# Kernel optimization log

Hardware: AMD Instinct MI355X
Metric: run time of the kernel (lower is better)

## Reference

```python
import math
import jax
import jax.numpy as jnp
from jax import lax
import numpy as np

D_MODEL = 1024
BATCH = 16
SEQ = 4096
DEPTH = 4

CTX_LEN = 256
GRID_W = 64
D_MIX = D_MODEL
GROUP_W = D_MIX // 4
H_A = 4
HKV_A = 2
G_A = H_A // HKV_A
DH_A = GROUP_W // H_A
WINDOW = 128
BLK = 128
HY_W = GROUP_W
HY_ORDER = 2
HY_SHORT = 3
HY_BANDS = 16
HY_EMB = 1 + 2 * HY_BANDS
HY_HID = 64
HY_TARGET = 1e-2
HY_FAST = 0.3
HY_SLOW = 1.5
H_C = 4
DH_C = GROUP_W // H_C
CHUNK_C = 64
H_D = 4
DH_D = GROUP_W // (2 * H_D)
N_EXPERTS = 16
EC_CAPACITY = 2
D_EXPERT = D_MODEL
ROPE_BASE = 10000.0
EPS = 1e-6
NEG = -1e30
IN_SPLITS = (H_A * DH_A, HKV_A * DH_A, HKV_A * DH_A,
             3 * HY_W,
             H_C * DH_C, H_C * DH_C, H_C * DH_C, H_C * DH_C,
             4 * H_C,
             2 * H_D * DH_D, 2 * H_D * DH_D, 2 * H_D * DH_D)
IN_WIDTH = sum(IN_SPLITS)


def _rms(x, g):
    xf = x.astype(jnp.float32)
    y = xf * lax.rsqrt(jnp.mean(xf * xf, axis=-1, keepdims=True) + EPS)
    return y.astype(x.dtype) * g.astype(x.dtype)


def _split_cols(p):
    return jnp.split(p, np.cumsum(IN_SPLITS)[:-1].tolist(), axis=-1)


def _axial_tables(T, dh):
    rows = T // GRID_W
    r = jnp.broadcast_to(jnp.arange(rows, dtype=jnp.float32)[:, None], (rows, GRID_W)).reshape(T)
    col = jnp.broadcast_to(jnp.arange(GRID_W, dtype=jnp.float32)[None, :], (rows, GRID_W)).reshape(T)
    nf = dh // 4
    inv = ROPE_BASE ** (-jnp.arange(nf, dtype=jnp.float32) / nf)
    ang = jnp.stack([r[:, None] * inv, col[:, None] * inv], axis=1)
    return jnp.cos(ang), jnp.sin(ang)


def _rope2d(x, cos, sin):
    nf = x.shape[-1] // 4
    xr = x.reshape(*x.shape[:-1], 2, 2, nf)
    bshape = (x.shape[1],) + (1,) * (x.ndim - 3) + (2, nf)
    c = cos.reshape(bshape).astype(x.dtype)
    s = sin.reshape(bshape).astype(x.dtype)
    a, b = xr[..., 0, :], xr[..., 1, :]
    return jnp.stack([a * c - b * s, b * c + a * s], axis=-2).reshape(x.shape)


def _sink_softmax(s, sink):
    m = jnp.maximum(jnp.max(s, axis=-1, keepdims=True), sink)
    p = jnp.exp(s - m)
    return p / (jnp.sum(p, axis=-1, keepdims=True) + jnp.exp(sink - m))


def _window_gqa(qc, kc, vc, ql, kl, vl, q_gain, k_gain, sink, cos, sin, ctx_out):
    B, T = ql.shape[:2]
    S = kc.shape[1]
    nb = T // BLK
    scale = DH_A ** -0.5
    sink_hg = sink.astype(jnp.float32).reshape(HKV_A, G_A, 1, 1)
    kc = _rms(kc.reshape(B, S, HKV_A, DH_A), k_gain)
    vc = vc.reshape(B, S, HKV_A, DH_A)
    ql = _rope2d(_rms(ql.reshape(B, T, H_A, DH_A), q_gain), cos, sin)
    kl = _rope2d(_rms(kl.reshape(B, T, HKV_A, DH_A), k_gain), cos, sin)
    qb = ql.reshape(B, nb, BLK, HKV_A, G_A, DH_A)

    def windows(t):
        tp = jnp.pad(t, ((0, 0), (BLK, BLK), (0, 0), (0, 0))).reshape(B, nb + 2, BLK, HKV_A, DH_A)
        return jnp.concatenate([tp[:, :-2], tp[:, 1:-1], tp[:, 2:]], axis=2)

    kw = windows(kl)
    vw = windows(vl.reshape(B, T, HKV_A, DH_A))
    kpos = jnp.arange(-BLK, T + BLK).reshape(nb + 2, BLK)
    kpos = jnp.concatenate([kpos[:-2], kpos[1:-1], kpos[2:]], axis=1)
    qpos = jnp.arange(T).reshape(nb, BLK)
    valid = ((jnp.abs(qpos[:, :, None] - kpos[:, None, :]) <= WINDOW)
             & (kpos >= 0)[:, None, :] & (kpos < T)[:, None, :])
    s_loc = jnp.einsum('bnqhgd,bnkhd->bnhgqk', qb, kw).astype(jnp.float32) * scale
    s_loc = jnp.where(valid[None, :, None, None], s_loc, NEG)
    s_ctx = jnp.einsum('bnqhgd,bkhd->bnhgqk', qb, kc).astype(jnp.float32) * scale
    p = _sink_softmax(jnp.concatenate([s_loc, s_ctx], axis=-1), sink_hg).astype(vl.dtype)
    nk = 3 * BLK
    ol = (jnp.einsum('bnhgqk,bnkhd->bnqhgd', p[..., :nk], vw)
          + jnp.einsum('bnhgqk,bkhd->bnqhgd', p[..., nk:], vc)).reshape(B, T, H_A * DH_A)
    oc = None
    if ctx_out:
        qcg = _rms(qc.reshape(B, S, H_A, DH_A), q_gain).reshape(B, S, HKV_A, G_A, DH_A)
        sc = jnp.einsum('bqhgd,bkhd->bhgqk', qcg, kc).astype(jnp.float32) * scale
        pc = _sink_softmax(sc, sink_hg).astype(vc.dtype)
        oc = jnp.einsum('bhgqk,bkhd->bqhgd', pc, vc).reshape(B, S, H_A * DH_A)
    return oc, ol


def _hyena_spectra(L, fw1, fb1, freq, fw2, fb2, fw3):
    f32 = jnp.float32
    t = jnp.linspace(0.0, 1.0, L, dtype=f32)[:, None]
    w = 2.0 * math.pi * jnp.arange(L, dtype=f32)[:, None] / L
    bands = jnp.linspace(1e-4, HY_BANDS - 1, HY_BANDS, dtype=f32)
    z = jnp.concatenate([t, jnp.cos(bands * w), -jnp.sin(bands * w)], axis=-1)
    fr = freq.astype(f32)
    h = jnp.sin(fr * (z @ fw1.astype(f32) + fb1.astype(f32)))
    h = jnp.sin(fr * (h @ fw2.astype(f32) + fb2.astype(f32)))
    h = (h @ fw3.astype(f32)).reshape(L, 2, HY_ORDER, HY_W)
    deltas = jnp.abs(jnp.linspace(math.log(HY_TARGET) / HY_SLOW, math.log(HY_TARGET) / HY_FAST, HY_W, dtype=f32))
    h = h * jnp.exp(-t * deltas)[:, None, None, :]
    two_sided = jnp.concatenate([h[:, 0], jnp.zeros((1, HY_ORDER, HY_W), f32), jnp.flip(h[1:, 1], axis=0)], axis=0)
    two_sided = two_sided * lax.rsqrt(jnp.sum(two_sided * two_sided, axis=0, keepdims=True) + EPS)
    return jnp.fft.rfft(two_sided, axis=0)


def _fftconv(z, spec, bias):
    L = z.shape[1]
    zf = z.astype(jnp.float32)
    y = jnp.fft.irfft(jnp.fft.rfft(zf, n=2 * L, axis=1) * spec, n=2 * L, axis=1)[:, :L]
    return (y + zf * bias.astype(jnp.float32)).astype(z.dtype)


def _hyena_mixer(uc, ul, conv_w, fw1, fb1, freq, fw2, fb2, fw3, bias, ctx_out):
    def run(u):
        L = u.shape[1]
        up = jnp.pad(u, ((0, 0), (1, 1), (0, 0)))
        u = conv_w[0] * up[:, 0:L] + conv_w[1] * up[:, 1:L + 1] + conv_w[2] * up[:, 2:L + 2]
        v, x1, x2 = jnp.split(u, 3, axis=-1)
        spec = _hyena_spectra(L, fw1, fb1, freq, fw2, fb2, fw3)
        z = v
        for n, gate in enumerate((x1, x2)):
            z = gate * _fftconv(z, spec[:, n], bias[n])
        return z
    return (run(uc) if ctx_out else None), run(ul)


def _mlstm_scan(q, k, v, ig, lf, state, emit):
    B, H, T, d = q.shape
    nc = T // CHUNK_C

    def chunks(t):
        return jnp.moveaxis(t.reshape(B, H, nc, CHUNK_C, *t.shape[3:]), 2, 0)

    tril = jnp.tril(jnp.ones((CHUNK_C, CHUNK_C), dtype=bool))

    def step(carry, xs):
        C, n, m = carry
        qc, kc, vc, ic, fc = xs
        b = jnp.cumsum(fc, axis=-1)
        g_end = b[..., -1:] - b + ic
        m_new = jnp.maximum(b[..., -1] + m, jnp.max(g_end, axis=-1))
        w_prev = jnp.exp(b[..., -1] + m - m_new)
        w_tok = jnp.exp(g_end - m_new[..., None])
        C_new = w_prev[..., None, None] * C + jnp.einsum('bhs,bhse,bhsk->bhek', w_tok, vc, kc)
        n_new = w_prev[..., None] * n + jnp.einsum('bhs,bhsk->bhk', w_tok, kc)
        if not emit:
            return (C_new, n_new, m_new), None
        logw = jnp.where(tril, b[..., :, None] - b[..., None, :] + ic[..., None, :], NEG)
        inter = b + m[..., None]
        m_t = jnp.maximum(inter, jnp.max(logw, axis=-1))
        w_in = jnp.exp(inter - m_t)
        s = jnp.einsum('bhtk,bhsk->bhts', qc, kc) * jnp.exp(logw - m_t[..., None])
        num = w_in[..., None] * jnp.einsum('bhek,bhtk->bhte', C, qc) + jnp.einsum('bhts,bhse->bhte', s, vc)
        den = w_in * jnp.einsum('bhk,bhtk->bht', n, qc) + jnp.sum(s, axis=-1)
        h = num / jnp.maximum(jnp.abs(den), jnp.exp(-m_t))[..., None]
        return (C_new, n_new, m_new), h

    carry, hs = lax.scan(step, state, tuple(chunks(t) for t in (q, k, v, ig, lf)))
    if not emit:
        return None, carry
    return jnp.moveaxis(hs, 0, 2).reshape(B, H, T, d), carry


def _mlstm_mixer(pc, pl, b_gate, norm_gain, ctx_out):
    f32 = jnp.float32

    def prep(q, k, v, g):
        B, L = q.shape[:2]

        def heads(t):
            return jnp.swapaxes(t.reshape(B, L, H_C, DH_C), 1, 2).astype(f32)

        gates = jnp.moveaxis(g.reshape(B, L, 4, H_C).astype(f32) + b_gate.astype(f32), 1, -1)
        return heads(q), heads(k) * DH_C ** -0.5, heads(v), gates

    qc, kc, vc, oc_pre, gc = pc
    ql, kl, vl, ol_pre, gl = pl
    Qc, Kc, Vc, Gc = prep(qc, kc, vc, gc)
    Ql, Kl, Vl, Gl = prep(ql, kl, vl, gl)
    B = ql.shape[0]
    s0 = (jnp.zeros((B, H_C, DH_C, DH_C), f32), jnp.zeros((B, H_C, DH_C), f32), jnp.zeros((B, H_C), f32))
    lsig = jax.nn.log_sigmoid

    def flip(t):
        return jnp.flip(t, axis=2)

    hcf, sf = _mlstm_scan(Qc, Kc, Vc, Gc[:, 0], lsig(Gc[:, 2]), s0, ctx_out)
    hlf, _ = _mlstm_scan(Ql, Kl, Vl, Gl[:, 0], lsig(Gl[:, 2]), sf, True)
    hcb, sb = _mlstm_scan(flip(Qc), flip(Kc), flip(Vc), flip(Gc[:, 1]), flip(lsig(Gc[:, 3])), s0, ctx_out)
    hlb, _ = _mlstm_scan(flip(Ql), flip(Kl), flip(Vl), flip(Gl[:, 1]), flip(lsig(Gl[:, 3])), sb, True)

    def out(h, o_pre):
        B_, L = o_pre.shape[:2]
        h = jnp.swapaxes(h, 1, 2)
        o = jax.nn.sigmoid(o_pre.reshape(B_, L, H_C, DH_C).astype(f32))
        return (o * _rms(h, norm_gain)).astype(o_pre.dtype).reshape(B_, L, H_C * DH_C)

    yl = out(hlf + flip(hlb), ol_pre)
    yc = out(hcf + flip(hcb), oc_pre) if ctx_out else None
    return yc, yl


def _diff_attn(qc, kc, vc, ql, kl, vl, q_gain, k_gain, lq1, lk1, lq2, lk2, sub_gain, lam_init, cos, sin, ctx_out):
    B, T = ql.shape[:2]
    S = kc.shape[1]
    nb = T // BLK
    scale = DH_D ** -0.5
    f32 = jnp.float32
    lam = (jnp.exp(jnp.sum(lq1.astype(f32) * lk1.astype(f32)))
           - jnp.exp(jnp.sum(lq2.astype(f32) * lk2.astype(f32))) + lam_init)
    kc = _rms(kc.reshape(B, S, H_D, 2, DH_D), k_gain)
    vc = vc.reshape(B, S, H_D, 2 * DH_D)
    ql = _rope2d(_rms(ql.reshape(B, T, H_D, 2, DH_D), q_gain), cos, sin)
    kl = _rope2d(_rms(kl.reshape(B, T, H_D, 2, DH_D), k_gain), cos, sin)
    k_all = jnp.concatenate([kl, kc], axis=1)
    v_all = jnp.concatenate([vl.reshape(B, T, H_D, 2 * DH_D), vc], axis=1)

    def attend(q, k, v):
        s = jnp.einsum('bqhcd,bkhcd->bhcqk', q, k).astype(f32) * scale
        p = jax.nn.softmax(s, axis=-1)
        a = (p[:, :, 0] - lam * p[:, :, 1]).astype(v.dtype)
        return jnp.einsum('bhqk,bkhe->bqhe', a, v)

    def post(o):
# ... rest of the reference not shown
```

## Files before the change

### kernel.hip

```cpp
#include <hip/hip_runtime.h>
#include <stdint.h>
#include <stdio.h>

typedef unsigned short bf16_t;
typedef short bf16x8 __attribute__((ext_vector_type(8)));
typedef short s16x4 __attribute__((ext_vector_type(4)));
typedef float f32x4 __attribute__((ext_vector_type(4)));
typedef float f32x16 __attribute__((ext_vector_type(16)));
typedef unsigned u32x4 __attribute__((ext_vector_type(4)));
typedef unsigned u32x2 __attribute__((ext_vector_type(2)));
#define LAS __attribute__((address_space(3)))

#define NB 16
#define TL 4096
#define TCX 256
#define DM 1024
#define NROWL 65536
#define NROWC 4096
#define NROW 69632
#define PW 2304
#define INW 3088
#define NEXP 16
#define CAPL 512
#define CAPC 32
#define SLOTS_E 8704
#define NSLOT 139264
#define DEPTH 4
#define NTHR 512
#define LDS_BYTES 155648
#define EPSF 1e-6f
#define LOG2E 1.4426950408889634f

constexpr size_t al256(size_t x) { return (x + 255) & ~size_t(255); }
constexpr size_t WS_BAR   = 0;
constexpr size_t WS_MOD   = al256(WS_BAR + 16384);
constexpr size_t MOD_BYTES = al256((size_t)17 * 6144 * 4);
constexpr size_t WS_HID2L = al256(WS_MOD + 2 * MOD_BYTES);
constexpr size_t WS_HID2C = al256(WS_HID2L + (size_t)4096 * 64 * 4);
constexpr size_t WS_GATES = al256(WS_HID2C + (size_t)256 * 64 * 4);
constexpr size_t WS_AFF   = al256(WS_GATES + (size_t)NROW * 16 * 4);
constexpr size_t WS_SROW  = al256(WS_AFF + (size_t)NROW * 16 * 4);
constexpr size_t WS_SGATE = al256(WS_SROW + (size_t)NSLOT * 4);
constexpr size_t WS_INV   = al256(WS_SGATE + (size_t)NSLOT * 4);
constexpr size_t WS_MLS   = al256(WS_INV + (size_t)NROW * 16 * 4);
constexpr size_t WS_FBUF  = al256(WS_MLS + (size_t)128 * 68 * 4 * 4);
constexpr size_t WS_ROPE  = al256(WS_FBUF + (size_t)256 * 8256 * 2);
constexpr size_t WS_CTX   = al256(WS_ROPE + (size_t)64 * 24 * 8);
constexpr size_t WS_U     = al256(WS_CTX + (size_t)NROWC * DM * 4);
constexpr size_t WS_WOUT  = al256(WS_U + (size_t)(NROW + 3072) * DM * 2);
constexpr size_t WS_WGU   = al256(WS_WOUT + (size_t)DM * DM * 2);
constexpr size_t WS_WD    = al256(WS_WGU + (size_t)NEXP * 2048 * DM * 2);
constexpr size_t WS_P     = al256(WS_WD + (size_t)NEXP * DM * DM * 2);
constexpr size_t WS_UT    = al256(WS_P + (size_t)NROW * PW * 2);
constexpr size_t WS_XE    = al256(WS_UT + (size_t)768 * NROW * 2);
constexpr size_t WS_END   = al256(WS_XE + (size_t)NSLOT * DM * 2);
constexpr size_t WS_HID   = WS_P;
constexpr size_t WS_MLA   = WS_XE;
constexpr size_t WS_MLN   = al256(WS_MLA + (size_t)128 * 68 * 4096 * 2);
constexpr size_t WS_YT    = al256(WS_MLN + (size_t)128 * 68 * 64 * 4);
static_assert(WS_YT + (size_t)256 * NROW * 2 <= WS_END, "alias overflow");
static_assert((size_t)NSLOT * DM * 2 <= (size_t)NROW * PW * 2, "hid alias overflow");

struct Params {
    const float* in[34];
    float* out;
    unsigned char* ws;
};
enum { I_X = 0, I_C, I_CTX, I_CCTX, I_WADA, I_BADA, I_N1G, I_N2G, I_WIN, I_BGATE, I_AQN, I_AKN, I_ASINK, I_HYCONV, I_FW1, I_FB1, I_FREQ, I_FW2, I_FB2, I_FW3,
       I_HYBIAS, I_MLNORM, I_DQN, I_DKN, I_LQ1, I_LK1, I_LQ2, I_LK2, I_DSUB, I_WOUT, I_WROUTER, I_WEG, I_WEU, I_WED };

__device__ __forceinline__ int my_tid() { int t = threadIdx.x; asm volatile("" : "+v"(t)); return t; }
#define GAS __attribute__((address_space(1)))
__device__ __forceinline__ unsigned char* launder_ws(unsigned char* q) { GAS unsigned char* g = (GAS unsigned char*)q; asm volatile("" : "+s"(g)); return (unsigned char*)g; }
#define CAS __attribute__((address_space(4)))
__device__ __forceinline__ const float* pin_ptr(int i) { const CAS char* ka = (const CAS char*)__builtin_amdgcn_kernarg_segment_ptr(); asm volatile("" : "+s"(ka));
    const GAS float* g = *(const GAS float* const CAS*)(ka + 8 * i); return (const float*)g; }
#define PIN(i) pin_ptr(i)
#define POUT() ((float*)pin_ptr(34))
__device__ __forceinline__ float bf2f(bf16_t v) { return __uint_as_float((unsigned)v << 16); }
__device__ __forceinline__ bf16_t f2bf(float f) { unsigned u = __float_as_uint(f); u += 0x7fffu + ((u >> 16) & 1u); return (bf16_t)(u >> 16); }
__device__ __forceinline__ unsigned pack_bf16(float lo, float hi) { return (unsigned)f2bf(lo) | ((unsigned)f2bf(hi) << 16); }
__device__ __forceinline__ float bflo(unsigned w) { return __uint_as_float(w << 16); }
__device__ __forceinline__ float bfhi(unsigned w) { return __uint_as_float(w & 0xffff0000u); }
template <int CTRL> __device__ __forceinline__ float dpp_get(float v) { return __int_as_float(__builtin_amdgcn_update_dpp(0, __float_as_int(v), CTRL, 0xf, 0xf, true)); }
#define DPP_XOR1 0xB1
#define DPP_XOR2 0x4E
#define DPP_HMIRROR 0x141
#define DPP_MIRROR 0x140
#define DPP_ROR8 0x128
__device__ __forceinline__ float wave_sum(float v) {
    v += dpp_get<DPP_XOR1>(v); v += dpp_get<DPP_XOR2>(v); v += dpp_get<DPP_HMIRROR>(v); v += dpp_get<DPP_MIRROR>(v);
    const int iv = __float_as_int(v);
    return (__int_as_float(__builtin_amdgcn_readlane(iv, 0)) + __int_as_float(__builtin_amdgcn_readlane(iv, 16))) + (__int_as_float(__builtin_amdgcn_readlane(iv, 32)) + __int_as_float(__builtin_amdgcn_readlane(iv, 48)));
// ... 360 lines not shown
        for (int ai = 0; ai < 2; ++ai)
#pragma unroll
            for (int m = 0; m < 4; ++m) { bf16_t* rowp = base + (size_t)(row0 + ai * 128 + m * 16) * ldc + col0;
#pragma unroll
                for (int bj = 0; bj < 2; ++bj) { const f32x4 v0 = acc[ai][bj][m][0], v1 = acc[ai][bj][m][1];
                    u32x4 w; w.x = pg8::cvt_pk_bf16(v0[0], v0[1]); w.y = pg8::cvt_pk_bf16(v0[2], v0[3]); w.z = pg8::cvt_pk_bf16(v1[0], v1[1]); w.w = pg8::cvt_pk_bf16(v1[2], v1[3]);
                    *(u32x4*)(rowp + bj * 128) = w; } }
    } };
__device__ __forceinline__ float silu_mul(float g, float u) { return g * u * __builtin_amdgcn_rcpf(1.0f + fast_exp2(-g * LOG2E)); }
struct EpiGU { static constexpr bool PERM = true; bf16_t* HID;
    __device__ __forceinline__ void operator()(const f32x4 (&acc)[2][2][4][2], const Unit& u, int wr, int wc, int fr, int fq) const {
        const int row0 = u.pm * 256 + wr * 64 + fr, col0 = (u.pn & 7) * 128 + wc * 32 + 8 * fq;
#pragma unroll
        for (int ai = 0; ai < 2; ++ai)
#pragma unroll
            for (int m = 0; m < 4; ++m) { bf16_t* rowp = HID + (size_t)(row0 + ai * 128 + m * 16) * DM + col0;
                const f32x4 g0 = acc[ai][0][m][0], g1 = acc[ai][0][m][1], u0 = acc[ai][1][m][0], u1 = acc[ai][1][m][1];
                u32x4 w; w.x = pg8::cvt_pk_bf16(silu_mul(g0[0], u0[0]), silu_mul(g0[1], u0[1])); w.y = pg8::cvt_pk_bf16(silu_mul(g0[2], u0[2]), silu_mul(g0[3], u0[3]));
                w.z = pg8::cvt_pk_bf16(silu_mul(g1[0], u1[0]), silu_mul(g1[1], u1[1])); w.w = pg8::cvt_pk_bf16(silu_mul(g1[2], u1[2]), silu_mul(g1[3], u1[3]));
                *(u32x4*)rowp = w; }
    } };
struct EpiDown { static constexpr bool PERM = true; bf16_t* Y; const float* sgate;
    __device__ __forceinline__ void operator()(const f32x4 (&acc)[2][2][4][2], const Unit& u, int wr, int wc, int fr, int fq) const {
        const int row0 = u.pm * 256 + wr * 64 + fr, col0 = (u.pn & 3) * 256 + wc * 32 + 8 * fq;
#pragma unroll
        for (int ai = 0; ai < 2; ++ai)
#pragma unroll
            for (int m = 0; m < 4; ++m) { const int r = row0 + ai * 128 + m * 16; const float gt = sgate[r]; bf16_t* rowp = Y + (size_t)r * DM + col0;
#pragma unroll
                for (int bj = 0; bj < 2; ++bj) { const f32x4 v0 = acc[ai][bj][m][0] * gt, v1 = acc[ai][bj][m][1] * gt;
                    u32x4 w; w.x = pg8::cvt_pk_bf16(v0[0], v0[1]); w.y = pg8::cvt_pk_bf16(v0[2], v0[3]); w.z = pg8::cvt_pk_bf16(v1[0], v1[1]); w.w = pg8::cvt_pk_bf16(v1[2], v1[3]);
                    *(u32x4*)(rowp + bj * 128) = w; } }
    } };
struct EpiOut { static constexpr bool PERM = false; const float* srcL; const float* srcC; float* dstL; float* dstC; const float* MOD;
    __device__ __forceinline__ void operator()(const f32x4 (&acc)[2][2][4][2], const Unit& u, int wr, int wc, int fr, int fq) const {
        const float* src; float* dst; const float* gt; int rbase;
        if (u.pm < 256) { src = srcL; dst = dstL; rbase = u.pm * 256; gt = MOD + (size_t)(u.pm >> 4) * 6144 + 2048; }
        else { src = srcC; dst = dstC; rbase = (u.pm - 256) * 256; gt = MOD + (size_t)16 * 6144 + 2048; }
        const int row0 = rbase + wr * 64 + fr, col0 = u.pn * 256 + wc * 32 + 4 * fq;
        f32x4 gv[2][2];
#pragma unroll
        for (int bj = 0; bj < 2; ++bj)
#pragma unroll
            for (int n = 0; n < 2; ++n) gv[bj][n] = *(const f32x4*)(gt + col0 + bj * 128 + n * 16);
#pragma unroll
        for (int ai = 0; ai < 2; ++ai)
#pragma unroll
            for (int m = 0; m < 4; ++m) { const size_t off = (size_t)(row0 + ai * 128 + m * 16) * DM + col0;
#pragma unroll
                for (int bj = 0; bj < 2; ++bj)
#pragma unroll
                    for (int n = 0; n < 2; ++n) { const f32x4 s = *(const f32x4*)(src + off + bj * 128 + n * 16);
                        *(f32x4*)(dst + off + bj * 128 + n * 16) = s + gv[bj][n] * acc[ai][bj][m][n]; } }
    } };

__device__ __forceinline__ f32x16 mma32(const bf16_t* A, int lda, const bf16_t* Bt, int ldb, int K, f32x16 acc, int lane) {
    const int r = lane & 31, h = lane >> 5;
    const bf16_t* ap = A + r * lda + 8 * h; const bf16_t* bp = Bt + r * ldb + 8 * h;
    for (int k = 0; k < K; k += 16) {
        const bf16x8 a = *(const bf16x8*)(ap + k); const bf16x8 b = *(const bf16x8*)(bp + k);
        acc = __builtin_amdgcn_mfma_f32_32x32x16_bf16(a, b, acc, 0, 0, 0);
    }
    return acc;
}
#define CROW(reg, lane) (((reg) & 3) + 8 * ((reg) >> 2) + 4 * ((lane) >> 5))
typedef short v4i16_t __attribute__((ext_vector_type(4)));
__device__ __forceinline__ s16x4 tr_read(const LAS unsigned char* ptr) { return __builtin_bit_cast(s16x4, __builtin_amdgcn_ds_read_tr16_b64_v4i16((LAS v4i16_t*)ptr)); }
struct TrDesc { const float* src; bf16_t* dst; int src_ld, src_col0, k0, n0; };
__device__ __forceinline__ void tr_load(const TrDesc& d, int t, float4 (&v)[2]) {
#pragma unroll
    for (int p = 0; p < 2; ++p) { const int j = (t >> 4) + 32 * p; v[p] = *(const float4*)(d.src + (size_t)(d.k0 + j) * d.src_ld + d.src_col0 + (t & 15) * 4); }
}
__device__ __forceinline__ void tr_store(unsigned char* smem, const TrDesc& d, int t, const float4 (&v)[2]) {
    float* tile = (float*)smem;
#pragma unroll
    for (int p = 0; p < 2; ++p) { const int j = (t >> 4) + 32 * p; float* q = tile + j * 65 + (t & 15) * 4; q[0] = v[p].x; q[1] = v[p].y; q[2] = v[p].z; q[3] = v[p].w; }
    __syncthreads();
    { const int i = t >> 3, kc = (t & 7) * 8;
      u32x4 w;
      w.x = pack_bf16(tile[(kc + 0) * 65 + i], tile[(kc + 1) * 65 + i]); w.y = pack_bf16(tile[(kc + 2) * 65 + i], tile[(kc + 3) * 65 + i]);
      w.z = pack_bf16(tile[(kc + 4) * 65 + i], tile[(kc + 5) * 65 + i]); w.w = pack_bf16(tile[(kc + 6) * 65 + i], tile[(kc + 7) * 65 + i]);
      *(u32x4*)(d.dst + (size_t)(d.n0 + i) * DM + d.k0 + kc) = w; }
    __syncthreads();
}

template <int PART>
// ... 82 lines not shown
                else { const int bi = (j - 1) & 15; const float band = 1e-4f + (float)bi * ((15.0f - 1e-4f) / 15.0f); const float w = 6.283185307179586f * (float)lag / (float)L; const float a = band * w;
                       v = (j <= 16) ? cosf(a) : -sinf(a); }
                zf[li * 36 + j] = v; }
            __syncthreads();
            const float* fw1 = PIN(I_FW1) + (size_t)l * 33 * 64; const float* fb1 = PIN(I_FB1) + l * 64; const float* fr = PIN(I_FREQ) + l * 64;
            const float* fw2 = PIN(I_FW2) + (size_t)l * 64 * 64; const float* fb2 = PIN(I_FB2) + l * 64;
            float a = fb1[j];
#pragma unroll 3
            for (int i = 0; i < 33; ++i) a += zf[li * 36 + i] * fw1[i * 64 + j];
            h1s[li * 64 + j] = sinf(fr[j] * a);
            __syncthreads();
            float a2 = fb2[j];
#pragma unroll 4
            for (int i = 0; i < 64; ++i) a2 += h1s[li * 64 + i] * fw2[i * 64 + j];
            float* H2 = (float*)(ws + (isc ? WS_HID2C : WS_HID2L));
            H2[(size_t)lag * 64 + j] = sinf(fr[j] * a2);
            __syncthreads();
        }
    }
}

template <int WHICH>
__device__ __forceinline__ void phase_norm(const Params& p, int l, unsigned char* smem) {
    unsigned char* ws = launder_ws(p.ws);
    const int tid = my_tid(), lane = tid & 63, wave = tid >> 6;
    float* Wg = (float*)smem;
    for (int idx = tid; idx < 16384; idx += NTHR) { const int k = idx >> 4, j = idx & 15;
        Wg[j * 1024 + k] = (WHICH == 1) ? PIN(I_WIN)[(size_t)l * DM * INW + (size_t)k * INW + 2304 + j] : PIN(I_WROUTER)[(size_t)l * DM * 16 + k * 16 + j]; }
    __syncthreads();
    const float* gain = PIN(WHICH == 1 ? I_N1G : I_N2G) + (size_t)l * DM;
    const float* MOD = (const float*)(ws + WS_MOD + (size_t)(l & 1) * MOD_BYTES);
    bf16_t* U = (bf16_t*)(ws + WS_U);
    float* outv = (float*)(ws + (WHICH == 1 ? WS_GATES : WS_AFF));
    const float* xl = (WHICH == 1 && l == 0) ? PIN(I_X) : POUT();
    const float* xc = (WHICH == 1 && l == 0) ? PIN(I_CTX) : (const float*)(ws + WS_CTX);
    const int rstride = gridDim.x * 8;
    float4 cur[4];
    { const int row = blockIdx.x * 8 + wave; const float* src = row < NROWL ? xl + (size_t)row * DM : xc + (size_t)(row - NROWL) * DM;
#pragma unroll
      for (int i = 0; i < 4; ++i) cur[i] = *(const float4*)(src + 256 * i + 4 * lane); }
    const int nrows = (WHICH == 2 && l == DEPTH - 1) ? NROWL : NROW;
    for (int row = blockIdx.x * 8 + wave; row < nrows; row += rstride) {
        float4 nxt[4];
        { const int r2 = row + rstride < nrows ? row + rstride : row; const float* s2 = r2 < NROWL ? xl + (size_t)r2 * DM : xc + (size_t)(r2 - NROWL) * DM;
#pragma unroll
          for (int i = 0; i < 4; ++i) nxt[i] = *(const float4*)(s2 + 256 * i + 4 * lane); }
        const float* mod = MOD + (size_t)(row < NROWL ? (row >> 12) : 16) * 6144 + (WHICH == 1 ? 0 : 3072);
        float ss = 0.f;
#pragma unroll
        for (int i = 0; i < 4; ++i) ss += cur[i].x * cur[i].x + cur[i].y * cur[i].y + cur[i].z * cur[i].z + cur[i].w * cur[i].w;
        ss = wave_sum(ss);
        const float inv = rsqrtf(ss * (1.0f / 1024.0f) + EPSF);
        float part[16];
#pragma unroll
        for (int j = 0; j < 16; ++j) part[j] = 0.f;
#pragma unroll
        for (int i = 0; i < 4; ++i) { const int k = 256 * i + 4 * lane;
            const float4 v = cur[i];
            const float4 g = *(const float4*)(gain + k), sh = *(const float4*)(mod + k), sc = *(const float4*)(mod + 1024 + k);
            float4 h; h.x = v.x * inv * g.x * (1.f + sc.x) + sh.x; h.y = v.y * inv * g.y * (1.f + sc.y) + sh.y; h.z = v.z * inv * g.z * (1.f + sc.z) + sh.z; h.w = v.w * inv * g.w * (1.f + sc.w) + sh.w;
            u32x2 w; w.x = pack_bf16(h.x, h.y); w.y = pack_bf16(h.z, h.w);
            *(u32x2*)(U + (size_t)row * DM + k) = w;
#pragma unroll
            for (int j = 0; j < 16; ++j) { const float4 wv = *(const float4*)(Wg + j * 1024 + k); part[j] += h.x * wv.x + h.y * wv.y + h.z * wv.z + h.w * wv.w; }
            asm volatile("" ::: "memory"); }
#pragma unroll
        for (int i = 0; i < 4; ++i) cur[i] = nxt[i];
        float v1 = reduce16_transpose(part, lane);
        const int jx = ((lane >> 5) & 1) * 8 + ((lane >> 4) & 1) * 4 + ((lane >> 3) & 1) * 2 + ((lane >> 2) & 1);
        float val = v1;
        if (WHICH == 2) { const float mx = wave_max(v1); const float e = expf(v1 - mx); const float sum = wave_sum(e) * 0.25f; val = e / sum; }
        if ((lane & 3) == 0) outv[(size_t)row * 16 + jx] = val;
    }
    __syncthreads();
}

__device__ __forceinline__ void phase_prep(const Params& p, int l, unsigned char* smem) {
    unsigned char* ws = launder_ws(p.ws);
    const int tid = my_tid(), lane = tid & 63, wave = tid >> 6;
// ... 101 lines not shown
                if (k > T) pos = pg++; else if (k == T) { if (pe < need) pos = totg + pe; ++pe; }
                if (pos >= 0) { const int s = slotbase + pos; const int row = rowbase + i; SROW[s] = row; SGATE[s] = __uint_as_float(k); INV[(size_t)row * 16 + e] = s; } } }
        __syncthreads();
    }
}

__device__ __forceinline__ void phase_gather(const Params& p) {
    unsigned char* ws = launder_ws(p.ws);
    const int lane = my_tid() & 63, wave = my_tid() >> 6;
    const int* SROW = (const int*)(ws + WS_SROW);
    const bf16_t* U = (const bf16_t*)(ws + WS_U); bf16_t* XE = (bf16_t*)(ws + WS_XE);
    for (int s = blockIdx.x * 8 + wave; s < NSLOT; s += gridDim.x * 8) {
        const int row = SROW[s];
        const u32x4* src = (const u32x4*)(U + (size_t)row * DM); u32x4* dst = (u32x4*)(XE + (size_t)s * DM);
        const u32x4 a = src[lane], b = src[64 + lane];
        dst[lane] = a; dst[64 + lane] = b;
    }
}

template <bool NEXT>
__device__ __forceinline__ void phase_combine(const Params& p, int l, unsigned char* smem) {
    unsigned char* ws = launder_ws(p.ws);
    const int tid = my_tid(), lane = tid & 63, wave = tid >> 6;
    int* INV = (int*)(ws + WS_INV);
    const bf16_t* YS = (const bf16_t*)(ws + WS_XE);
    const float* MODc = (const float*)(ws + WS_MOD + (size_t)(l & 1) * MOD_BYTES);
    const float* MODn = (const float*)(ws + WS_MOD + (size_t)((l + 1) & 1) * MOD_BYTES);
    float* Wg = (float*)smem;
    bf16_t* U = (bf16_t*)(ws + WS_U); float* GT = (float*)(ws + WS_GATES);
    const float* gain = PIN(I_N1G) + (size_t)(NEXT ? l + 1 : 0) * DM;
    if (NEXT) { for (int idx = tid; idx < 16384; idx += NTHR) { const int k = idx >> 4, j = idx & 15; Wg[j * 1024 + k] = PIN(I_WIN)[(size_t)(l + 1) * DM * INW + (size_t)k * INW + 2304 + j]; }
        __syncthreads(); }
    const int rstride = gridDim.x * 8;
    float* ctxres = (float*)(ws + WS_CTX); float* outp = POUT();
    int myinv; float4 xc4[4];
    { const int row = blockIdx.x * 8 + wave; myinv = INV[(size_t)row * 16 + (lane & 15)];
      const float* x = row < NROWL ? outp + (size_t)row * DM : ctxres + (size_t)(row - NROWL) * DM;
#pragma unroll
      for (int i = 0; i < 4; ++i) xc4[i] = *(const float4*)(x + 256 * i + 4 * lane); }
    const int nrows = NEXT ? NROW : NROWL;
    for (int row = blockIdx.x * 8 + wave; row < nrows; row += rstride) {
        int ninv; float4 xn4[4];
        { const int r2 = row + rstride < nrows ? row + rstride : row; ninv = INV[(size_t)r2 * 16 + (lane & 15)];
          const float* x2 = r2 < NROWL ? outp + (size_t)r2 * DM : ctxres + (size_t)(r2 - NROWL) * DM;
#pragma unroll
          for (int i = 0; i < 4; ++i) xn4[i] = *(const float4*)(x2 + 256 * i + 4 * lane); }
        float acc[16];
#pragma unroll
        for (int j = 0; j < 16; ++j) acc[j] = 0.f;
        {
            unsigned msk = (unsigned)(__ballot(myinv >= 0 && lane < 16)) & 0xffffu;
            if (msk) {
                const int e0 = __ffs(msk) - 1; msk &= msk - 1;
                const int s0 = __shfl(myinv, e0);
                const bool two = msk != 0u; int s1 = s0;
                if (two) { const int e1 = __ffs(msk) - 1; msk &= msk - 1; s1 = __shfl(myinv, e1); }
                u32x2 w0[4], w1[4];
#pragma unroll
                for (int i = 0; i < 4; ++i) { w0[i] = *(const u32x2*)(YS + (size_t)s0 * DM + 256 * i + 4 * lane); w1[i] = *(const u32x2*)(YS + (size_t)s1 * DM + 256 * i + 4 * lane); }
                const float f1 = two ? 1.0f : 0.0f;
#pragma unroll
                for (int i = 0; i < 4; ++i) { acc[4 * i + 0] = bflo(w0[i].x) + f1 * bflo(w1[i].x); acc[4 * i + 1] = bfhi(w0[i].x) + f1 * bfhi(w1[i].x);
                    acc[4 * i + 2] = bflo(w0[i].y) + f1 * bflo(w1[i].y); acc[4 * i + 3] = bfhi(w0[i].y) + f1 * bfhi(w1[i].y); }
                while (msk) { const int e = __ffs(msk) - 1; msk &= msk - 1; const int s = __shfl(myinv, e);
#pragma unroll
                    for (int i = 0; i < 4; ++i) { const u32x2 w = *(const u32x2*)(YS + (size_t)s * DM + 256 * i + 4 * lane);
                        acc[4 * i + 0] += bflo(w.x); acc[4 * i + 1] += bfhi(w.x); acc[4 * i + 2] += bflo(w.y); acc[4 * i + 3] += bfhi(w.y); } }
            }
        }
        if (lane < 16) INV[(size_t)row * 16 + lane] = -1;
        float* x = row < NROWL ? outp + (size_t)row * DM : ctxres + (size_t)(row - NROWL) * DM;
        const int mrow = row < NROWL ? (row >> 12) : 16;
        const float* gt = MODc + (size_t)mrow * 6144 + 5120;
        float ss = 0.f;
#pragma unroll
        for (int i = 0; i < 4; ++i) { const int k = 256 * i + 4 * lane;
            float4 xv = xc4[i]; const float4 g = *(const float4*)(gt + k);
            xv.x += g.x * acc[4 * i + 0]; xv.y += g.y * acc[4 * i + 1]; xv.z += g.z * acc[4 * i + 2]; xv.w += g.w * acc[4 * i + 3];
            *(float4*)(x + k) = xv;
            acc[4 * i + 0] = xv.x; acc[4 * i + 1] = xv.y; acc[4 * i + 2] = xv.z; acc[4 * i + 3] = xv.w;
            ss += xv.x * xv.x + xv.y * xv.y + xv.z * xv.z + xv.w * xv.w; }
        myinv = ninv;
#pragma unroll
        for (int i = 0; i < 4; ++i) xc4[i] = xn4[i];
        if (NEXT) {
            ss = wave_sum(ss);
            const float inv = rsqrtf(ss * (1.0f / 1024.0f) + EPSF);
            const float* mod = MODn + (size_t)mrow * 6144;
            float part[16];
#pragma unroll
            for (int j = 0; j < 16; ++j) part[j] = 0.f;
#pragma unroll
            for (int i = 0; i < 4; ++i) { const int k = 256 * i + 4 * lane;
                const float4 g = *(const float4*)(gain + k), sh = *(const float4*)(mod + k), sc = *(const float4*)(mod + 1024 + k);
                float4 h; h.x = acc[4 * i + 0] * inv * g.x * (1.f + sc.x) + sh.x; h.y = acc[4 * i + 1] * inv * g.y * (1.f + sc.y) + sh.y; h.z = acc[4 * i + 2] * inv * g.z * (1.f + sc.z) + sh.z; h.w = acc[4 * i + 3] * inv * g.w * (1.f + sc.w) + sh.w;
                u32x2 w; w.x = pack_bf16(h.x, h.y); w.y = pack_bf16(h.z, h.w);
                *(u32x2*)(U + (size_t)row * DM + k) = w;
#pragma unroll
                for (int j = 0; j < 16; ++j) { const float4 wv = *(const float4*)(Wg + j * 1024 + k); part[j] += h.x * wv.x + h.y * wv.y + h.z * wv.z + h.w * wv.w; }
                asm volatile("" ::: "memory"); }
            const float v1 = reduce16_transpose(part, lane);
            const int jx = ((lane >> 5) & 1) * 8 + ((lane >> 4) & 1) * 4 + ((lane >> 3) & 1) * 2 + ((lane >> 2) & 1);
            if ((lane & 3) == 0) GT[(size_t)row * 16 + jx] = v1;
        }
    }
    __syncthreads();
}
struct AttnItem { int qrow0, qpos0, qcol, kcol, vcol, ycol; int nt0, krow0, kpos0, masked; int nt1, krow1; float M2, sink2, lam, postscale; const float* subgain; };
#define FA_LD 72

template <int NC>
__device__ __forceinline__ void fattn_item(const bf16_t* __restrict__ P, bf16_t* __restrict__ Y, const AttnItem& it, unsigned char* smem) {
// ... 702 lines not shown
__global__ void __launch_bounds__(NTHR, 2) trunk_fwd(Params p) {
    unsigned char* smem = smem_raw;
    volatile LAS unsigned* xbw = (volatile LAS unsigned*)(smem_raw + LDS_BYTES - 16);
    if (threadIdx.x == 0) { xbw[0] = 0u; xbw[1] = 0u; xbw[2] = 0u; xbw[3] = 0u; }
    __syncthreads();
    (void)xcd_barrier_post((unsigned*)(p.ws + WS_BAR), xbw);
    unsigned char* ws = p.ws;
    LAS unsigned char* lds = (LAS unsigned char*)smem_raw;
    const int G = gridDim.x, c = blockIdx.x;
    phase_W<0>(p, 0, smem);
    XBAR();
    phase_norm<1>(p, 0, smem);
    XBAR();
    for (int l = 0; l < DEPTH; ++l) {
        const bool last = (l == DEPTH - 1);
        REP(10) {   pg8::Gemm g; g.A = (const bf16_t*)(ws + WS_U); g.Bt = (const bf16_t*)(ws + WS_U); g.M = 0; g.N = 0; g.K = DM;
            InProjOrder S{G, c}; EpiInProj E{(bf16_t*)(ws + WS_P), (bf16_t*)(ws + WS_UT), PIN(I_DQN) + l * 32, PIN(I_DKN) + l * 32, (const float2*)(ws + WS_ROPE) + 64 * 16};
            pg8::gemm_phase(lds, g, S, E); }
        XBAR();
        phase_prep(p, l, smem);
        XBAR();
        REP(0) phase_hyena(p, l, smem);
        REP(1) phase_attnD(p, l, smem);
        REP(2) phase_attnA(p, l, smem);
        REP(3) phase_ml_local(p, l, smem);
        XBAR();
        phase_ml_scan(p);
        REP(9) phase_hy_transpose(p, l, smem);
        XBAR();
        REP(4) phase_ml_out(p, l, smem);
        XBAR();
        {   pg8::Gemm g; g.A = (const bf16_t*)(ws + WS_U); g.Bt = (const bf16_t*)(ws + WS_WOUT); g.M = 0; g.N = 0; g.K = DM;
            OutProjOrder S{G, c, last ? 256 : 272};
            EpiOut E{l == 0 ? p.in[I_X] : p.out, l == 0 ? p.in[I_CTX] : (const float*)(ws + WS_CTX), p.out, (float*)(ws + WS_CTX), (const float*)(ws + WS_MOD + (size_t)(l & 1) * MOD_BYTES)};
            pg8::gemm_phase(lds, g, S, E); }
        XBAR();
        REP(6) phase_norm<2>(p, l, smem);
        XBAR();
        REP(7) phase_topk(p, l, smem);
        XBAR();
        REP(11) {   pg8::Gemm g; g.A = (const bf16_t*)(ws + WS_U); g.Bt = (const bf16_t*)(ws + WS_WGU); g.M = 0; g.N = 0; g.K = DM;
            GateUpOrder S{G, c, last ? 32 : 34}; EpiGU E{(bf16_t*)(ws + WS_HID)};
            pg8::gemm_phase_gather(lds, g, S, E, (const int*)(ws + WS_SROW)); }
        XBAR();
        REP(12) {   pg8::Gemm g; g.A = (const bf16_t*)(ws + WS_HID); g.Bt = (const bf16_t*)(ws + WS_WD); g.M = 0; g.N = 0; g.K = DM;
            DownOrder S{G, c, last ? 32 : 34}; EpiDown E{(bf16_t*)(ws + WS_XE), (const float*)(ws + WS_SGATE)};
            pg8::gemm_phase(lds, g, S, E); }
        REP(5) if (l + 1 < DEPTH) phase_W<2>(p, l + 1, smem);
        XBAR();
        if (l + 1 < DEPTH) { REP(14) phase_combine<true>(p, l, smem); REP(5) phase_W<1>(p, l + 1, smem); XBAR(); }
        else phase_combine<false>(p, l, smem);
    }
}

extern "C" void kernel_launch(void* const* d_in, const int* in_sizes, int n_in, void* d_out, int out_size, void* d_ws, size_t ws_size, hipStream_t stream) {
    static int grid = 0;
    if (grid == 0) {
        if (n_in != 34 || out_size != NROWL * DM || ws_size < WS_END) { fprintf(stderr, "kernel_launch: unexpected shapes (n_in %d out %d ws %zu need %zu)\n", n_in, out_size, ws_size, (size_t)WS_END); grid = -1; return; }
        int dev = 0, cus = 0;
        if (hipGetDevice(&dev) != hipSuccess || hipDeviceGetAttribute(&cus, hipDeviceAttributeMultiprocessorCount, dev) != hipSuccess) { grid = -1; return; }
        if (hipFuncSetAttribute((const void*)trunk_fwd, hipFuncAttributeMaxDynamicSharedMemorySize, LDS_BYTES) != hipSuccess) { fprintf(stderr, "kernel_launch: hipFuncSetAttribute failed\n"); grid = -1; return; }
        int per_cu = 0;
        if (hipOccupancyMaxActiveBlocksPerMultiprocessor(&per_cu, (const void*)trunk_fwd, NTHR, LDS_BYTES) != hipSuccess || per_cu < 1) { fprintf(stderr, "kernel_launch: occupancy query says %d\n", per_cu); }
        (void)hipGetLastError();
        grid = cus;
        if (grid > 256) grid = 256;
        grid &= ~7;
// ... 9 lines not shown
```

Baseline: 13.85 ms.

## Keep intermediate residual stream in bf16 workspace instead of fp32

Adds a bf16 residual buffer for latent and context rows. The out-projection epilogue, the norm phases and the expert combine phase now read and write this buffer, so fp32 residual traffic through the output and context arrays is roughly halved. Only the final combine writes fp32 to the output. The epilogue switches to the permuted column layout so each lane writes 8 contiguous bf16 values. The cost is accuracy: the residual is rounded to bf16 after every update across the layers.

```diff
diff --git a/kernel.hip b/kernel.hip
--- a/kernel.hip
+++ b/kernel.hip
@@ -53,12 +53,13 @@
 constexpr size_t WS_P     = al256(WS_WD + (size_t)NEXP * DM * DM * 2);
 constexpr size_t WS_UT    = al256(WS_P + (size_t)NROW * PW * 2);
 constexpr size_t WS_XE    = al256(WS_UT + (size_t)768 * NROW * 2);
-constexpr size_t WS_END   = al256(WS_XE + (size_t)NSLOT * DM * 2);
+constexpr size_t WS_XB    = al256(WS_XE + (size_t)NSLOT * DM * 2);
+constexpr size_t WS_END   = al256(WS_XB + (size_t)NROW * DM * 2);
 constexpr size_t WS_HID   = WS_P;
 constexpr size_t WS_MLA   = WS_XE;
 constexpr size_t WS_MLN   = al256(WS_MLA + (size_t)128 * 68 * 4096 * 2);
 constexpr size_t WS_YT    = al256(WS_MLN + (size_t)128 * 68 * 64 * 4);
-static_assert(WS_YT + (size_t)256 * NROW * 2 <= WS_END, "alias overflow");
+static_assert(WS_YT + (size_t)256 * NROW * 2 <= WS_XB, "alias overflow");
 static_assert((size_t)NSLOT * DM * 2 <= (size_t)NROW * PW * 2, "hid alias overflow");
 
 struct Params {
@@ -485,26 +486,30 @@
                     u32x4 w; w.x = pg8::cvt_pk_bf16(v0[0], v0[1]); w.y = pg8::cvt_pk_bf16(v0[2], v0[3]); w.z = pg8::cvt_pk_bf16(v1[0], v1[1]); w.w = pg8::cvt_pk_bf16(v1[2], v1[3]);
                     *(u32x4*)(rowp + bj * 128) = w; } }
     } };
-struct EpiOut { static constexpr bool PERM = false; const float* srcL; const float* srcC; float* dstL; float* dstC; const float* MOD;
+struct EpiOut { static constexpr bool PERM = true; const float* srcL; const float* srcC; bf16_t* XB; const float* MOD; int first;
     __device__ __forceinline__ void operator()(const f32x4 (&acc)[2][2][4][2], const Unit& u, int wr, int wc, int fr, int fq) const {
-        const float* src; float* dst; const float* gt; int rbase;
-        if (u.pm < 256) { src = srcL; dst = dstL; rbase = u.pm * 256; gt = MOD + (size_t)(u.pm >> 4) * 6144 + 2048; }
-        else { src = srcC; dst = dstC; rbase = (u.pm - 256) * 256; gt = MOD + (size_t)16 * 6144 + 2048; }
-        const int row0 = rbase + wr * 64 + fr, col0 = u.pn * 256 + wc * 32 + 4 * fq;
+        const float* gt = MOD + (size_t)(u.pm < 256 ? (u.pm >> 4) : 16) * 6144 + 2048;
+        const int row0 = u.pm * 256 + wr * 64 + fr, col0 = u.pn * 256 + wc * 32 + 8 * fq;
         f32x4 gv[2][2];
 #pragma unroll
         for (int bj = 0; bj < 2; ++bj)
 #pragma unroll
-            for (int n = 0; n < 2; ++n) gv[bj][n] = *(const f32x4*)(gt + col0 + bj * 128 + n * 16);
+            for (int n = 0; n < 2; ++n) gv[bj][n] = *(const f32x4*)(gt + col0 + bj * 128 + n * 4);
 #pragma unroll
         for (int ai = 0; ai < 2; ++ai)
 #pragma unroll
-            for (int m = 0; m < 4; ++m) { const size_t off = (size_t)(row0 + ai * 128 + m * 16) * DM + col0;
-#pragma unroll
-                for (int bj = 0; bj < 2; ++bj)
-#pragma unroll
-                    for (int n = 0; n < 2; ++n) { const f32x4 s = *(const f32x4*)(src + off + bj * 128 + n * 16);
-                        *(f32x4*)(dst + off + bj * 128 + n * 16) = s + gv[bj][n] * acc[ai][bj][m][n]; } }
+            for (int m = 0; m < 4; ++m) { const int row = row0 + ai * 128 + m * 16;
+                bf16_t* xrow = XB + (size_t)row * DM + col0;
+                const float* frow = (row < NROWL ? srcL + (size_t)row * DM : srcC + (size_t)(row - NROWL) * DM) + col0;
+#pragma unroll
+                for (int bj = 0; bj < 2; ++bj) {
+                    f32x4 s0, s1;
+                    if (first) { s0 = *(const f32x4*)(frow + bj * 128); s1 = *(const f32x4*)(frow + bj * 128 + 4); }
+                    else { const u32x4 raw = *(const u32x4*)(xrow + bj * 128);
+                        s0 = (f32x4){bflo(raw.x), bfhi(raw.x), bflo(raw.y), bfhi(raw.y)}; s1 = (f32x4){bflo(raw.z), bfhi(raw.z), bflo(raw.w), bfhi(raw.w)}; }
+                    const f32x4 v0 = s0 + gv[bj][0] * acc[ai][bj][m][0], v1 = s1 + gv[bj][1] * acc[ai][bj][m][1];
+                    u32x4 w; w.x = pg8::cvt_pk_bf16(v0[0], v0[1]); w.y = pg8::cvt_pk_bf16(v0[2], v0[3]); w.z = pg8::cvt_pk_bf16(v1[0], v1[1]); w.w = pg8::cvt_pk_bf16(v1[2], v1[3]);
+                    *(u32x4*)(xrow + bj * 128) = w; } }
     } };
 
 __device__ __forceinline__ f32x16 mma32(const bf16_t* A, int lda, const bf16_t* Bt, int ldb, int K, f32x16 acc, int lane) {
@@ -653,19 +658,19 @@
     const float* MOD = (const float*)(ws + WS_MOD + (size_t)(l & 1) * MOD_BYTES);
     bf16_t* U = (bf16_t*)(ws + WS_U);
     float* outv = (float*)(ws + (WHICH == 1 ? WS_GATES : WS_AFF));
-    const float* xl = (WHICH == 1 && l == 0) ? PIN(I_X) : POUT();
-    const float* xc = (WHICH == 1 && l == 0) ? PIN(I_CTX) : (const float*)(ws + WS_CTX);
+    const float* xl = PIN(I_X); const float* xc = PIN(I_CTX);
+    const bf16_t* XB = (const bf16_t*)(ws + WS_XB);
     const int rstride = gridDim.x * 8;
+    const int nrows = (WHICH == 2 && l == DEPTH - 1) ? NROWL : NROW;
+#define NM_LOAD(dst, r) do { if (WHICH == 1) { const float* s_ = (r) < NROWL ? xl + (size_t)(r) * DM : xc + (size_t)((r) - NROWL) * DM; \
+            _Pragma("unroll") for (int i = 0; i < 4; ++i) dst[i] = *(const float4*)(s_ + 256 * i + 4 * lane); } \
+        else { const bf16_t* s_ = XB + (size_t)(r) * DM; \
+            _Pragma("unroll") for (int i = 0; i < 4; ++i) { const u32x2 w_ = *(const u32x2*)(s_ + 256 * i + 4 * lane); dst[i] = make_float4(bflo(w_.x), bfhi(w_.x), bflo(w_.y), bfhi(w_.y)); } } } while (0)
     float4 cur[4];
-    { const int row = blockIdx.x * 8 + wave; const float* src = row < NROWL ? xl + (size_t)row * DM : xc + (size_t)(row - NROWL) * DM;
-#pragma unroll
-      for (int i = 0; i < 4; ++i) cur[i] = *(const float4*)(src + 256 * i + 4 * lane); }
-    const int nrows = (WHICH == 2 && l == DEPTH - 1) ? NROWL : NROW;
+    { const int row = blockIdx.x * 8 + wave; NM_LOAD(cur, row); }
     for (int row = blockIdx.x * 8 + wave; row < nrows; row += rstride) {
         float4 nxt[4];
-        { const int r2 = row + rstride < nrows ? row + rstride : row; const float* s2 = r2 < NROWL ? xl + (size_t)r2 * DM : xc + (size_t)(r2 - NROWL) * DM;
-#pragma unroll
-          for (int i = 0; i < 4; ++i) nxt[i] = *(const float4*)(s2 + 256 * i + 4 * lane); }
+        { const int r2 = row + rstride < nrows ? row + rstride : row; NM_LOAD(nxt, r2); }
         const float* mod = MOD + (size_t)(row < NROWL ? (row >> 12) : 16) * 6144 + (WHICH == 1 ? 0 : 3072);
         float ss = 0.f;
 #pragma unroll
@@ -833,19 +838,17 @@
     if (NEXT) { for (int idx = tid; idx < 16384; idx += NTHR) { const int k = idx >> 4, j = idx & 15; Wg[j * 1024 + k] = PIN(I_WIN)[(size_t)(l + 1) * DM * INW + (size_t)k * INW + 2304 + j]; }
         __syncthreads(); }
     const int rstride = gridDim.x * 8;
-    float* ctxres = (float*)(ws + WS_CTX); float* outp = POUT();
-    int myinv; float4 xc4[4];
+    bf16_t* XB = (bf16_t*)(ws + WS_XB); float* outp = POUT();
+    int myinv; u32x2 xc4[4];
     { const int row = blockIdx.x * 8 + wave; myinv = INV[(size_t)row * 16 + (lane & 15)];
-      const float* x = row < NROWL ? outp + (size_t)row * DM : ctxres + (size_t)(row - NROWL) * DM;
-#pragma unroll
-      for (int i = 0; i < 4; ++i) xc4[i] = *(const float4*)(x + 256 * i + 4 * lane); }
+#pragma unroll
+      for (int i = 0; i < 4; ++i) xc4[i] = *(const u32x2*)(XB + (size_t)row * DM + 256 * i + 4 * lane); }
     const int nrows = NEXT ? NROW : NROWL;
     for (int row = blockIdx.x * 8 + wave; row < nrows; row += rstride) {
-        int ninv; float4 xn4[4];
+        int ninv; u32x2 xn4[4];
         { const int r2 = row + rstride < nrows ? row + rstride : row; ninv = INV[(size_t)r2 * 16 + (lane & 15)];
-          const float* x2 = r2 < NROWL ? outp + (size_t)r2 * DM : ctxres + (size_t)(r2 - NROWL) * DM;
-#pragma unroll
-          for (int i = 0; i < 4; ++i) xn4[i] = *(const float4*)(x2 + 256 * i + 4 * lane); }
+#pragma unroll
+          for (int i = 0; i < 4; ++i) xn4[i] = *(const u32x2*)(XB + (size_t)r2 * DM + 256 * i + 4 * lane); }
         float acc[16];
 #pragma unroll
         for (int j = 0; j < 16; ++j) acc[j] = 0.f;
@@ -870,15 +873,15 @@
             }
         }
         if (lane < 16) INV[(size_t)row * 16 + lane] = -1;
-        float* x = row < NROWL ? outp + (size_t)row * DM : ctxres + (size_t)(row - NROWL) * DM;
         const int mrow = row < NROWL ? (row >> 12) : 16;
         const float* gt = MODc + (size_t)mrow * 6144 + 5120;
         float ss = 0.f;
 #pragma unroll
         for (int i = 0; i < 4; ++i) { const int k = 256 * i + 4 * lane;
-            float4 xv = xc4[i]; const float4 g = *(const float4*)(gt + k);
+            float4 xv = make_float4(bflo(xc4[i].x), bfhi(xc4[i].x), bflo(xc4[i].y), bfhi(xc4[i].y)); const float4 g = *(const float4*)(gt + k);
             xv.x += g.x * acc[4 * i + 0]; xv.y += g.y * acc[4 * i + 1]; xv.z += g.z * acc[4 * i + 2]; xv.w += g.w * acc[4 * i + 3];
-            *(float4*)(x + k) = xv;
+            if (NEXT) { u32x2 w; w.x = pack_bf16(xv.x, xv.y); w.y = pack_bf16(xv.z, xv.w); *(u32x2*)(XB + (size_t)row * DM + k) = w; }
+            else *(float4*)(outp + (size_t)row * DM + k) = xv;
             acc[4 * i + 0] = xv.x; acc[4 * i + 1] = xv.y; acc[4 * i + 2] = xv.z; acc[4 * i + 3] = xv.w;
             ss += xv.x * xv.x + xv.y * xv.y + xv.z * xv.z + xv.w * xv.w; }
         myinv = ninv;
@@ -1647,7 +1650,7 @@
         XBAR();
         {   pg8::Gemm g; g.A = (const bf16_t*)(ws + WS_U); g.Bt = (const bf16_t*)(ws + WS_WOUT); g.M = 0; g.N = 0; g.K = DM;
             OutProjOrder S{G, c, last ? 256 : 272};
-            EpiOut E{l == 0 ? p.in[I_X] : p.out, l == 0 ? p.in[I_CTX] : (const float*)(ws + WS_CTX), p.out, (float*)(ws + WS_CTX), (const float*)(ws + WS_MOD + (size_t)(l & 1) * MOD_BYTES)};
+            EpiOut E{PIN(I_X), PIN(I_CTX), (bf16_t*)(ws + WS_XB), (const float*)(ws + WS_MOD + (size_t)(l & 1) * MOD_BYTES), l == 0 ? 1 : 0};
             pg8::gemm_phase(lds, g, S, E); }
         XBAR();
         REP(6) phase_norm<2>(p, l, smem);
```

Result: faster. 13.44 ms (-3.0%).
